# Performance work log

Hardware: AMD Instinct MI355X
Metric: run time of the kernel (lower is better)

## Reference

```python
"""Hybrid bidirectional encoder layer (parallel head groups, Hymba-style).

Inputs:
  x : (BATCH, SEQ, D_MODEL) residual stream
  p : (DEPTH, BATCH, SEQ, 256) per-layer input embeddings
  plus per-layer parameters stacked along a leading DEPTH axis.
Output:
  (BATCH, SEQ, D_MODEL)

Per layer:
  hn = RMSNorm_pre(h)
  [u_s | z_s | q | k | v | z_n] = hn @ W_in          (one combined projection)
  SSM head groups : bidirectional S5 (32 groups x 16 ch, 64-dim complex diagonal
                    state per group, ZOH), + D*u, GELU, half-GLU, * SiLU(z_s)
  NA heads        : 2-D neighbourhood attention on a (ROWS x 64) token grid,
                    window min(8,ROWS) x 16 clamped at borders, learned 2-D
                    relative position bias, * SiLU(z_n)
  h = h + RMSNorm_post(concat(ssm, na) @ W_out)
  h = h + sigmoid(h @ W_pg) * RMSNorm(p[i] @ W_ple)
"""
import math
import jax, jax.numpy as jnp
from jax import lax

D_MODEL = 1024
BATCH = 4
SEQ = 8192
DEPTH = 1

D_PLE = 256
GRID_W = 64
D_SSM = 512
SSM_GROUP = 16
N_SSM_GROUPS = D_SSM // SSM_GROUP
SSM_STATE = 64
DT_MIN = 1e-3
DT_MAX = 1e-1
D_NA = 512
NA_HEADS = 8
NA_HEAD_DIM = D_NA // NA_HEADS
NA_ROWS_MAX = 8
NA_COLS = 16
D_MIX = D_SSM + D_NA
D_IN_PROJ = 2 * D_SSM + 4 * D_NA
EPS = 1e-6


def rms_norm(x, gain):
    xf = x.astype(jnp.float32)
    y = xf * lax.rsqrt(jnp.mean(xf * xf, axis=-1, keepdims=True) + EPS)
    return (y * gain.astype(jnp.float32)).astype(x.dtype)


def _complex_linear_combine(left, right):
    a1r, a1i, b1r, b1i = left
    a2r, a2i, b2r, b2i = right
    return (a2r * a1r - a2i * a1i,
            a2r * a1i + a2i * a1r,
            a2r * b1r - a2i * b1i + b2r,
            a2r * b1i + a2i * b1r + b2i)


def s5_bidirectional(u, a_re, a_im, log_dt, b_re, b_im, c_re, c_im, d):
    """u: (B, L, D_SSM). a_*: (2, G, P); log_dt: (2, G); b_*: (2, G, P, H);
    c_*: (2, G, H, P); d: (G, H). Returns (B, L, D_SSM) float32."""
    f32 = jnp.float32
    bsz, seqlen, _ = u.shape
    uf = u.astype(f32).reshape(bsz, seqlen, N_SSM_GROUPS, SSM_GROUP)
    y = uf * d.astype(f32)
    for direction in range(2):
        ar = a_re[direction].astype(f32)
        ai = a_im[direction].astype(f32)
        dt = jnp.exp(log_dt[direction].astype(f32))[:, None]
        mag = jnp.exp(dt * ar)
        abar_re = mag * jnp.cos(dt * ai)
        abar_im = mag * jnp.sin(dt * ai)
        num_re = abar_re - 1.0
        num_im = abar_im
        denom = ar * ar + ai * ai
        coef_re = (num_re * ar + num_im * ai) / denom
        coef_im = (num_im * ar - num_re * ai) / denom
        br = b_re[direction].astype(f32)
        bi = b_im[direction].astype(f32)
        bbar_re = coef_re[..., None] * br - coef_im[..., None] * bi
        bbar_im = coef_re[..., None] * bi + coef_im[..., None] * br
        bu_re = jnp.einsum('blgh,gph->blgp', uf, bbar_re)
        bu_im = jnp.einsum('blgh,gph->blgp', uf, bbar_im)
        shp = (1, seqlen, N_SSM_GROUPS, SSM_STATE)
        a_seq_re = jnp.broadcast_to(abar_re, shp)
        a_seq_im = jnp.broadcast_to(abar_im, shp)
        _, _, h_re, h_im = lax.associative_scan(
            _complex_linear_combine, (a_seq_re, a_seq_im, bu_re, bu_im),
            reverse=(direction == 1), axis=1)
        cr = c_re[direction].astype(f32)
        ci = c_im[direction].astype(f32)
        y = y + jnp.einsum('blgp,ghp->blgh', h_re, cr) - jnp.einsum('blgp,ghp->blgh', h_im, ci)
    return y.reshape(bsz, seqlen, D_SSM)


def neighborhood_attention_2d(q, k, v, rpb):
    """q, k, v: (B, L, D_NA); rpb: (NA_HEADS, 2*NA_ROWS_MAX-1, 2*NA_COLS-1).
    Tokens on a (ROWS, GRID_W) grid; each query attends to a kh x NA_COLS
    window of neighbours clamped inside the grid. Returns (B, L, D_NA)."""
    f32 = jnp.float32
    bsz, seqlen, _ = q.shape
    rows = seqlen // GRID_W
    kh = min(NA_ROWS_MAX, rows)
    shp = (bsz, rows, GRID_W, NA_HEADS, NA_HEAD_DIM)
    q = q.reshape(shp)
    k = k.reshape(shp)
    v = v.reshape(shp)
    r = jnp.arange(rows)
    row_start = jnp.clip(r - kh // 2, 0, rows - kh)
    row_idx = row_start[:, None] + jnp.arange(kh)[None, :]
    k_blk = k[:, row_idx]
    v_blk = v[:, row_idx]
    c = jnp.arange(GRID_W)
    col_start = jnp.clip(c - NA_COLS // 2, 0, GRID_W - NA_COLS)
    col_in = (c[None, :] >= col_start[:, None]) & (c[None, :] < col_start[:, None] + NA_COLS)
    dr = row_idx - r[:, None] + (NA_ROWS_MAX - 1)
    dc = jnp.clip(c[None, :] - c[:, None] + (NA_COLS - 1), 0, 2 * NA_COLS - 2)
    bias = rpb.astype(f32)[:, dr[:, None, :, None], dc[None, :, None, :]]
    scale = NA_HEAD_DIM ** -0.5
    scores = jnp.einsum('brqhd,brikhd->bhrqik', q, k_blk,
                        preferred_element_type=f32) * scale + bias
    scores = jnp.where(col_in[:, None, :], scores, jnp.finfo(f32).min)
    probs = jax.nn.softmax(scores, axis=(-2, -1))
    out = jnp.einsum('bhrqik,brikhd->brqhd', probs.astype(v.dtype), v_blk)
    return out.reshape(bsz, seqlen, D_NA)


def setup_inputs(seed: int = 0) -> dict:
    key = jax.random.key(seed)
    ks = jax.random.split(key, 24)
    f32 = jnp.float32
    G, P, H = N_SSM_GROUPS, SSM_STATE, SSM_GROUP
    nrm = lambda kk, shape, s: jax.random.normal(kk, shape, f32) * s
    n_idx = jnp.arange(P, dtype=f32)
    return {
        "x": nrm(ks[0], (BATCH, SEQ, D_MODEL), 1.0),
        "p": nrm(ks[1], (DEPTH, BATCH, SEQ, D_PLE), 1.0),
        "norm_pre": 1.0 + nrm(ks[2], (DEPTH, D_MODEL), 0.02),
        "norm_post": 1.0 + nrm(ks[3], (DEPTH, D_MODEL), 0.02),
        "w_in": nrm(ks[4], (DEPTH, D_MODEL, D_IN_PROJ), D_MODEL ** -0.5),
        "ssm_a_re": -0.5 + nrm(ks[5], (DEPTH, 2, G, P), 0.01),
        "ssm_a_im": math.pi * n_idx + nrm(ks[6], (DEPTH, 2, G, P), 0.01),
        "ssm_log_dt": jax.random.uniform(ks[7], (DEPTH, 2, G), f32,
                                         minval=math.log(DT_MIN), maxval=math.log(DT_MAX)),
        "ssm_b_re": nrm(ks[8], (DEPTH, 2, G, P, H), H ** -0.5),
        "ssm_b_im": nrm(ks[9], (DEPTH, 2, G, P, H), H ** -0.5),
        "ssm_c_re": nrm(ks[10], (DEPTH, 2, G, H, P), P ** -0.5),
        "ssm_c_im": nrm(ks[11], (DEPTH, 2, G, H, P), P ** -0.5),
        "ssm_d": nrm(ks[12], (DEPTH, G, H), 1.0),
        "w_glu": nrm(ks[13], (DEPTH, D_SSM, D_SSM), D_SSM ** -0.5),
        "b_glu": nrm(ks[14], (DEPTH, D_SSM), 0.01),
        "na_rpb": nrm(ks[15], (DEPTH, NA_HEADS, 2 * NA_ROWS_MAX - 1, 2 * NA_COLS - 1), 0.02),
        "w_out": nrm(ks[16], (DEPTH, D_MIX, D_MODEL), D_MIX ** -0.5),
        "w_ple": nrm(ks[17], (DEPTH, D_PLE, D_MODEL), D_PLE ** -0.5),
        "ple_norm": 1.0 + nrm(ks[18], (DEPTH, D_MODEL), 0.02),
        "w_ple_gate": nrm(ks[19], (DEPTH, D_MODEL, D_MODEL), D_MODEL ** -0.5),
    }


def reference(x, p, norm_pre, norm_post, w_in, ssm_a_re, ssm_a_im, ssm_log_dt,
              ssm_b_re, ssm_b_im, ssm_c_re, ssm_c_im, ssm_d, w_glu, b_glu,
              na_rpb, w_out, w_ple, ple_norm, w_ple_gate):
    h = x
    splits = [D_SSM, 2 * D_SSM, 2 * D_SSM + D_NA, 2 * D_SSM + 2 * D_NA, 2 * D_SSM + 3 * D_NA]
    for i in range(DEPTH):
        hn = rms_norm(h, norm_pre[i])
        proj = hn @ w_in[i]
        u_s, z_s, q, k, v, z_n = jnp.split(proj, splits, axis=-1)
        y_s = s5_bidirectional(u_s, ssm_a_re[i], ssm_a_im[i], ssm_log_dt[i],
                               ssm_b_re[i], ssm_b_im[i], ssm_c_re[i], ssm_c_im[i], ssm_d[i])
        y_s = jax.nn.gelu(y_s.astype(hn.dtype))
        y_s = y_s * jax.nn.sigmoid(y_s @ w_glu[i] + b_glu[i])
        y_s = y_s * jax.nn.silu(z_s)
        y_n = neighborhood_attention_2d(q, k, v, na_rpb[i]) * jax.nn.silu(z_n)
        mix = jnp.concatenate([y_s, y_n], axis=-1) @ w_out[i]
        h = h + rms_norm(mix, norm_post[i])
        e = rms_norm(p[i] @ w_ple[i], ple_norm[i])
        h = h + jax.nn.sigmoid(h @ w_ple_gate[i]) * e
    return h
```

## Files before the change

### kernel.hip

```cpp
#include <hip/hip_runtime.h>
#include <hip/hip_cooperative_groups.h>
#include <stdint.h>
#include <stdio.h>
namespace cg = cooperative_groups;

#ifndef MK_MULTI
#define MK_MULTI 0
#endif

typedef unsigned short bf16_t;
typedef short bf16x8 __attribute__((ext_vector_type(8)));
typedef float f32x4 __attribute__((ext_vector_type(4)));
typedef unsigned u32x4 __attribute__((ext_vector_type(4)));
typedef unsigned u32x2 __attribute__((ext_vector_type(2)));

constexpr int T = 32768, DM = 1024, SEQ = 8192, DPLE = 256, DIN = 3072;
constexpr int LC = 64;
constexpr int NCH = T / LC;
constexpr int CPB = SEQ / LC;
constexpr int KU = LC * 16;
constexpr int NS = 256;
constexpr int KA = KU + NS;
constexpr float EPS = 1e-6f;

constexpr size_t MB = 1ull << 20;
constexpr size_t OFF_XN = 0;
constexpr size_t OFF_MIXIN = OFF_XN;
constexpr size_t OFF_PB = OFF_XN + 64 * MB;
constexpr size_t OFF_WIN = OFF_PB + 16 * MB;
constexpr size_t OFF_WGLU = OFF_WIN + 6 * MB;
constexpr size_t OFF_WOUT = OFF_WGLU + 1 * MB;
constexpr size_t OFF_WPLE = OFF_WOUT + 2 * MB;
constexpr size_t OFF_WPG = OFF_WPLE + 1 * MB;
constexpr size_t OFF_UA = OFF_WPG + 2 * MB;
constexpr size_t OFF_ZS = OFF_UA + 40 * MB;
constexpr size_t OFF_Q = OFF_ZS + 32 * MB;
constexpr size_t OFF_K = OFF_Q + 32 * MB;
constexpr size_t OFF_VT = OFF_K + 32 * MB;
constexpr size_t OFF_ZN = OFF_VT + 32 * MB;
constexpr size_t OFF_MIX = OFF_Q;
constexpr size_t OFF_HB = OFF_VT;
constexpr size_t OFF_LAM = OFF_ZN + 32 * MB;
constexpr size_t OFF_BBAR = OFF_LAM + 3 * MB;
constexpr size_t OFF_KTAB = OFF_BBAR + 1 * MB;
constexpr size_t OFF_TQ = OFF_KTAB + 4 * MB;
constexpr size_t OFF_ERAW = OFF_TQ;
constexpr size_t OFF_PM = OFF_TQ + 80 * MB;
constexpr size_t OFF_S = OFF_PM + 16 * MB;
constexpr size_t OFF_YS = OFF_S + 16 * MB;
constexpr size_t OFF_SS = OFF_YS + 32 * MB;
constexpr size_t OFF_ESS = OFF_SS + 2 * MB;
constexpr size_t OFF_RSTD = OFF_ESS + 2 * MB;
constexpr size_t OFF_BAR = OFF_RSTD + 1 * MB;
constexpr size_t WS_END = OFF_BAR + 1 * MB;

#define TID ((int)(threadIdx.x & 255))
struct Params {
    const float *x, *p, *norm_pre, *norm_post, *w_in, *a_re, *a_im, *log_dt, *b_re, *b_im, *c_re, *c_im, *ssm_d, *w_glu, *b_glu, *rpb, *w_out, *w_ple, *ple_norm, *w_pg;
    float* out;
    unsigned char* ws;
};

__device__ __forceinline__ unsigned pk2(float lo, float hi) { unsigned r; asm("v_cvt_pk_bf16_f32 %0, %1, %2" : "=v"(r) : "v"(lo), "v"(hi)); return r; }
__device__ __forceinline__ float bflo(unsigned w) { return __uint_as_float(w << 16); }
__device__ __forceinline__ float bfhi(unsigned w) { return __uint_as_float(w & 0xffff0000u); }
__device__ __forceinline__ void store_bf4(bf16_t* p, f32x4 v) { u32x2 w; w.x = pk2(v[0], v[1]); w.y = pk2(v[2], v[3]); *(u32x2*)p = w; }
__device__ __forceinline__ f32x4 load_bf4(const bf16_t* p) { u32x2 w = *(const u32x2*)p; f32x4 v; v[0] = bflo(w.x); v[1] = bfhi(w.x); v[2] = bflo(w.y); v[3] = bfhi(w.y); return v; }
__device__ __forceinline__ float sigmoidf_(float v) { return 1.f / (1.f + __expf(-v)); }
__device__ __forceinline__ float gelu_tanh(float v) { const float u = 0.7978845608028654f * (v + 0.044715f * v * v * v); const float th = 1.f - 2.f / (__expf(2.f * u) + 1.f); return 0.5f * v * (1.f + th); }

constexpr int LDS_BYTES = 131072;
namespace pg8 {
#define PG8_LAS __attribute__((address_space(3)))
constexpr int BM = 256, BK = 64, HALF = 128, HTB = HALF * BK * 2  , STAGE_BYTES = 8 * HTB;
__host__ __device__ __forceinline__ int lds_byte(int r, int c) { const int st = (r >> 4) * 2 + (c >> 5), rr = r & 15, cc = c & 31, ob = rr * 64 + cc * 2; return st * 1024 + (ob ^ (((ob >> 9) & 1) << 5)); }
__host__ __device__ __forceinline__ void stage_rc(int b, int& R, int& C) { const int st = b / 1024, sb = b % 1024, swz = sb ^ (((sb >> 9) & 1) << 5); R = (st >> 1) * 16 + swz / 64; C = (st & 1) * 32 + (swz % 64) / 2; }
__host__ __device__ __forceinline__ int perm32(int rho) { const int n = rho >> 4, i = rho & 15; return 8 * (i >> 2) + 4 * n + (i & 3); }
struct Unit { int pm, pn; };
struct Gemm { const bf16_t* A; const bf16_t* Bt; int lda, K; };
struct Order {
    int rank, R, n_x, nn, n0, m0;
    __device__ __forceinline__ bool next(int i, Unit& u) const { const int l = rank + R * i; if (l >= n_x) return false; u.pn = n0 + l % nn; u.pm = m0 + l / nn; return true; }
    __device__ __forceinline__ void a_ready(const Unit&) const {}
    __device__ __forceinline__ void done(const Unit&) const {}
};
template <class Epi, class Sched, bool ALIGN_EPI = false, bool SP2 = false>
__device__ __forceinline__ void gemm_phase(PG8_LAS unsigned char* lds, const Gemm g, const Sched& S, const Epi& E) {
    const int tid = threadIdx.x, wid = __builtin_amdgcn_readfirstlane(tid >> 6), lane = tid & 63, wr = wid >> 2, wc = wid & 3, fr = lane & 15, fq = lane >> 4;
    const int K = g.K, nt = K / BK;
    unsigned voffA[2], voffB[2];
#pragma unroll
    for (int i = 0; i < 2; ++i) { int R, C; stage_rc(tid * 16 + i * 8192, R, C); const int Rb = Epi::PERM ? ((R & ~31) + perm32(R & 31)) : R;
        voffA[i] = (unsigned)(R * g.lda + C) * 2u; voffB[i] = (unsigned)(Rb * K + C) * 2u; }
    const size_t kstep = (size_t)(BK * 2);
    const size_t hstep = (size_t)HALF * K * 2, hstepA = (size_t)HALF * g.lda * 2;
    const size_t tstep = 2 * hstep, tstepA = 2 * hstepA;
    const unsigned ldsw = (unsigned)wid * 1024u;
    const int aoff = lds_byte(wr * 64 + fr, fq * 8), boff = lds_byte(wc * 32 + fr, fq * 8);
#define PG8_SA(b, h) (((b) * 2 + (h)) * HTB)
#define PG8_SB(b, h) ((4 + (b) * 2 + (h)) * HTB)
#define PG8_STAGE(bufoff, gbase, voff) do { _Pragma("unroll") for (int _i = 0; _i < 2; ++_i) \
        __builtin_amdgcn_global_load_lds((const unsigned*)((const char*)(gbase) + (voff)[_i]), (PG8_LAS unsigned*)(lds + (bufoff) + ldsw + _i * 8192), 16, 0, 0); } while (0)
#define PG8_LDA(dst, b, h) do { _Pragma("unroll") for (int m = 0; m < 4; ++m) _Pragma("unroll") for (int k = 0; k < 2; ++k) dst[m][k] = *(const PG8_LAS bf16x8*)(lds + PG8_SA(b, h) + aoff + m * 2048 + k * 1024); } while (0)
#define PG8_LDB(dst, b, h) do { _Pragma("unroll") for (int n = 0; n < 2; ++n) _Pragma("unroll") for (int k = 0; k < 2; ++k) dst[n][k] = *(const PG8_LAS bf16x8*)(lds + PG8_SB(b, h) + boff + n * 2048 + k * 1024); } while (0)
#define PG8_MMA(ai, bj, At, Bt) do { __builtin_amdgcn_s_setprio(1); _Pragma("unroll") for (int m = 0; m < 4; ++m) _Pragma("unroll") for (int n = 0; n < 2; ++n) _Pragma("unroll") for (int k = 0; k < 2; ++k) \
        acc[ai][bj][m][n] = __builtin_amdgcn_mfma_f32_16x16x32_bf16(Bt[n][k], At[m][k], acc[ai][bj][m][n], 0, 0, 0); __builtin_amdgcn_s_setprio(0); } while (0)
#define PG8_WAIT_V(n) asm volatile("s_waitcnt vmcnt(" #n ")" ::: "memory")
#define PG8_WAIT_L(n) asm volatile("s_waitcnt lgkmcnt(" #n ")" ::: "memory")
#define PG8_BAR __builtin_amdgcn_s_barrier()
#define PG8_SCHED __builtin_amdgcn_sched_barrier(0)
    Unit cur, nxt; int ui = 0;
    if (!S.next(0, cur)) return;
    f32x4 acc[2][2][4][2];
#pragma unroll
    for (int a = 0; a < 2; ++a)
#pragma unroll
        for (int b = 0; b < 2; ++b)
#pragma unroll
            for (int m = 0; m < 4; ++m)
#pragma unroll
                for (int n = 0; n < 2; ++n) acc[a][b][m][n] = (f32x4){0.f, 0.f, 0.f, 0.f};
    bf16x8 At[4][2], B0[2][2], B1[2][2];
    const char* cA = (const char*)g.A + (size_t)cur.pm * tstepA; const char* cB = (const char*)g.Bt + (size_t)cur.pn * tstep;
    S.a_ready(cur);
    if constexpr (SP2) {
        PG8_STAGE(PG8_SB(0, 0), cB, voffB); PG8_STAGE(PG8_SB(0, 1), cB + hstep, voffB); PG8_STAGE(PG8_SA(0, 0), cA, voffA); PG8_STAGE(PG8_SA(0, 1), cA + hstepA, voffA);
        if (wr == 1) PG8_BAR;
        PG8_WAIT_V(2); PG8_BAR;
        PG8_STAGE(PG8_SB(1, 0), cB + kstep, voffB); PG8_STAGE(PG8_SA(1, 0), cA + kstep, voffA); PG8_STAGE(PG8_SB(1, 1), cB + hstep + kstep, voffB);
        PG8_WAIT_V(6); PG8_BAR;
    } else {
        PG8_STAGE(PG8_SB(0, 0), cB, voffB); PG8_STAGE(PG8_SA(0, 0), cA, voffA); PG8_STAGE(PG8_SB(0, 1), cB + hstep, voffB); PG8_STAGE(PG8_SA(0, 1), cA + hstepA, voffA);
        if (wr == 1) PG8_BAR;
        PG8_WAIT_V(4); PG8_BAR;
        PG8_STAGE(PG8_SB(1, 0), cB + kstep, voffB); PG8_STAGE(PG8_SA(1, 0), cA + kstep, voffA); PG8_STAGE(PG8_SB(1, 1), cB + hstep + kstep, voffB);
        PG8_WAIT_V(6); PG8_BAR;
    }
    for (;;) {
        const bool has_next = S.next(ui + 1, nxt);
        const char* nA = has_next ? (const char*)g.A + (size_t)nxt.pm * tstepA : cA; const char* nB = has_next ? (const char*)g.Bt + (size_t)nxt.pn * tstep : cB;
        for (int t = 0; t < nt; t += 2) {
            const bool last = (t == nt - 2);
            const char* a1 = cA + (size_t)(t + 1) * kstep;
            const char* a2 = last ? nA : cA + (size_t)(t + 2) * kstep; const char* b2 = last ? nB : cB + (size_t)(t + 2) * kstep;
            const char* a3 = a2 + kstep; const char* b3 = b2 + kstep;
            if (last && has_next) S.a_ready(nxt);
            if constexpr (SP2) {
            PG8_LDB(B0, 0, 0); PG8_LDB(B1, 0, 1); PG8_SCHED; PG8_LDA(At, 0, 0); PG8_STAGE(PG8_SA(1, 1), a1 + hstepA, voffA);
            PG8_WAIT_V(8); PG8_WAIT_L(0); PG8_BAR; PG8_MMA(0, 0, At, B0); PG8_MMA(0, 1, At, B1); PG8_BAR; PG8_SCHED;
            PG8_LDA(At, 0, 1); PG8_STAGE(PG8_SB(0, 0), b2, voffB); PG8_STAGE(PG8_SB(0, 1), b2 + hstep, voffB); PG8_STAGE(PG8_SA(0, 0), a2, voffA);
            PG8_WAIT_V(8); PG8_WAIT_L(0); PG8_BAR; PG8_MMA(1, 0, At, B0); PG8_MMA(1, 1, At, B1); PG8_BAR; PG8_SCHED;
            PG8_LDB(B0, 1, 0); PG8_LDB(B1, 1, 1); PG8_SCHED; PG8_LDA(At, 1, 0); PG8_STAGE(PG8_SA(0, 1), a2 + hstepA, voffA);
            PG8_WAIT_V(8); PG8_WAIT_L(0); PG8_BAR; PG8_MMA(0, 0, At, B0); PG8_MMA(0, 1, At, B1); PG8_BAR; PG8_SCHED;
            PG8_LDA(At, 1, 1); PG8_STAGE(PG8_SB(1, 0), b3, voffB); PG8_STAGE(PG8_SB(1, 1), b3 + hstep, voffB); PG8_STAGE(PG8_SA(1, 0), a3, voffA);
            PG8_WAIT_V(8); PG8_WAIT_L(0); PG8_BAR; PG8_MMA(1, 0, At, B0); PG8_MMA(1, 1, At, B1); PG8_BAR; PG8_SCHED;
            } else {
            PG8_LDB(B0, 0, 0); PG8_SCHED; PG8_LDA(At, 0, 0); PG8_STAGE(PG8_SA(1, 1), a1 + hstepA, voffA);
            PG8_WAIT_L(8); PG8_BAR; PG8_WAIT_L(0); PG8_MMA(0, 0, At, B0); PG8_BAR; PG8_SCHED;
            PG8_LDB(B1, 0, 1); PG8_STAGE(PG8_SB(0, 0), b2, voffB);
            PG8_BAR; PG8_WAIT_L(0); PG8_MMA(0, 1, At, B1); PG8_BAR;
            PG8_LDA(At, 0, 1); PG8_STAGE(PG8_SA(0, 0), a2, voffA);
            PG8_BAR; PG8_WAIT_L(0); PG8_MMA(1, 0, At, B0); PG8_BAR; PG8_SCHED;
            PG8_STAGE(PG8_SB(0, 1), b2 + hstep, voffB);
            PG8_WAIT_V(6); PG8_BAR; PG8_MMA(1, 1, At, B1); PG8_BAR;
            PG8_LDB(B0, 1, 0); PG8_SCHED; PG8_LDA(At, 1, 0); PG8_STAGE(PG8_SA(0, 1), a2 + hstepA, voffA);
            PG8_WAIT_L(8); PG8_BAR; PG8_WAIT_L(0); PG8_MMA(0, 0, At, B0); PG8_BAR; PG8_SCHED;
            PG8_LDB(B1, 1, 1); PG8_STAGE(PG8_SB(1, 0), b3, voffB);
            PG8_BAR; PG8_WAIT_L(0); PG8_MMA(0, 1, At, B1); PG8_BAR;
            PG8_LDA(At, 1, 1); PG8_STAGE(PG8_SA(1, 0), a3, voffA);
            PG8_BAR; PG8_WAIT_L(0); PG8_MMA(1, 0, At, B0); PG8_BAR; PG8_SCHED;
            PG8_STAGE(PG8_SB(1, 1), b3 + hstep, voffB);
            PG8_WAIT_V(6); PG8_BAR; PG8_MMA(1, 1, At, B1); PG8_BAR;
            }
        }
        if constexpr (ALIGN_EPI) { if (wr == 0) PG8_BAR; }
        if constexpr (!Epi::AFTER_DRAIN) { E(acc, cur, wr, wc, fr, fq); S.done(cur); }
        if (!has_next) break;
#pragma unroll
        for (int a = 0; a < 2; ++a)
#pragma unroll
            for (int b = 0; b < 2; ++b)
#pragma unroll
                for (int m = 0; m < 4; ++m)
#pragma unroll
                    for (int n = 0; n < 2; ++n) acc[a][b][m][n] = (f32x4){0.f, 0.f, 0.f, 0.f};
        cur = nxt; cA = nA; cB = nB; ++ui;
        if constexpr (ALIGN_EPI) { if (wr == 1) PG8_BAR; }
    }
    PG8_WAIT_V(0);
    if constexpr (!ALIGN_EPI) { if (wr == 0) PG8_BAR; }
    PG8_BAR;
    if constexpr (Epi::AFTER_DRAIN) { E.fused(acc, cur, wr, wc, fr, fq, lds, wid, lane); S.done(cur); }
#undef PG8_SA
#undef PG8_SB
#undef PG8_STAGE
#undef PG8_LDA
#undef PG8_LDB
#undef PG8_MMA
#undef PG8_WAIT_V
#undef PG8_WAIT_L
#undef PG8_BAR
#undef PG8_SCHED
}
}

#define EPI_ROWS(...) _Pragma("unroll") for (int ai = 0; ai < 2; ++ai) _Pragma("unroll") for (int m = 0; m < 4; ++m) { const int row = u.pm * 256 + ai * 128 + wr * 64 + m * 16 + fr; __VA_ARGS__ asm volatile("" ::: "memory"); }
#define EPI_COLS(...) _Pragma("unroll") for (int bj = 0; bj < 2; ++bj) _Pragma("unroll") for (int n = 0; n < 2; ++n) { const int col = u.pn * 256 + bj * 128 + wc * 32 + n * 16 + fq * 4; const f32x4 v = acc[ai][bj][m][n]; __VA_ARGS__ }
typedef f32x4 acc_t[2][2][4][2];
struct EpiInProj {
    static constexpr bool PERM = false, AFTER_DRAIN = false;
    unsigned char* ws;
    __device__ __forceinline__ void operator()(const acc_t& acc, const pg8::Unit& u, int wr, int wc, int fr, int fq) const {
        const int sec = (u.pn * 256) >> 9;
        EPI_ROWS( const int t = row; EPI_COLS( const int nn = col & 511;
            if (sec == 0) { const int g = nn >> 4, hh = nn & 15, ch = t / LC, j = t % LC; store_bf4((bf16_t*)(ws + OFF_UA) + ((size_t)(g * NCH + ch)) * KA + j * 16 + hh, v); }
            else if (sec == 1) store_bf4((bf16_t*)(ws + OFF_ZS) + (size_t)t * 512 + nn, v);
            else if (sec == 2) store_bf4((bf16_t*)(ws + OFF_Q) + (size_t)t * 512 + nn, v * 0.125f);
            else if (sec == 3) store_bf4((bf16_t*)(ws + OFF_K) + (size_t)t * 512 + nn, v);
            else if (sec == 4) { const int b = t >> 13, l = t & 8191; bf16_t* vt = (bf16_t*)(ws + OFF_VT) + ((size_t)(b * 512 + nn)) * SEQ + l; const unsigned w0 = pk2(v[0], v[1]), w1 = pk2(v[2], v[3]);
                vt[0] = (bf16_t)(w0 & 0xffff); vt[SEQ] = (bf16_t)(w0 >> 16); vt[2 * SEQ] = (bf16_t)(w1 & 0xffff); vt[3 * SEQ] = (bf16_t)(w1 >> 16); }
            else store_bf4((bf16_t*)(ws + OFF_ZN) + (size_t)t * 512 + nn, v); ) )
    }
};
struct EpiS {
// ... 126 lines not shown
        }
        r -= U_X;
        {
            const size_t e0 = (size_t)r * 2048 + tid * 8; const f32x4 a = *(const f32x4*)(P.p + e0), b = *(const f32x4*)(P.p + e0 + 4);
            u32x4 w; w.x = pk2(a[0], a[1]); w.y = pk2(a[2], a[3]); w.z = pk2(b[0], b[1]); w.w = pk2(b[2], b[3]);
            *(u32x4*)((bf16_t*)(P.ws + OFF_PB) + e0) = w;
        }
    }
}

__device__ __forceinline__ void tq_unit(const Params& P, int u) {
    static_assert(LC == 64, "tq_unit / pm_unit thread maps assume 64-token chunks");
    const int g = u / LC, i = u % LC, tid = TID;
    const float* ktab = (const float*)(P.ws + OFF_KTAB); const float2* lampow = (const float2*)(P.ws + OFF_LAM); bf16_t* tq = (bf16_t*)(P.ws + OFF_TQ);
    const int h2 = (tid & 7) * 2;
#pragma unroll
    for (int half = 0; half < 2; ++half) {
        const int j = (tid >> 3) + 32 * half;
        const int ma = i > j ? i - j : 0, mb = j > i ? j - i : 0;
        const float wa = i >= j ? 1.f : 0.f, wb = j >= i ? 1.f : 0.f;
        const float* kf = ktab + ((size_t)((0 * 32 + g) * 64 + ma)) * 256 + h2; const float* kb = ktab + ((size_t)((1 * 32 + g) * 64 + mb)) * 256 + h2;
        float2 a[16], b[16];
#pragma unroll
        for (int h = 0; h < 16; ++h) { a[h] = *(const float2*)(kf + h * 16); b[h] = *(const float2*)(kb + h * 16); }
#pragma unroll
        for (int h = 0; h < 16; ++h) {
            float v0 = wa * a[h].x + wb * b[h].x, v1 = wa * a[h].y + wb * b[h].y;
            if (i == j) { const float dd = P.ssm_d[g * 16 + h]; v0 += (h == h2 ? dd : 0.f); v1 += (h == h2 + 1 ? dd : 0.f); }
            *(unsigned*)(tq + ((size_t)(g * KU + i * 16 + h)) * KA + j * 16 + h2) = pk2(v0, v1);
        }
    }
    {
        const int pn = tid & 127, dir = pn >> 6, p = pn & 63, m = dir == 0 ? i + 1 : LC - i;
        const float2 l = lampow[((size_t)((dir * 32 + g) * 64 + p)) * 65 + m];
        float cr[8], ci[8];
#pragma unroll
        for (int it = 0; it < 8; ++it) { const int h = it * 2 + (tid >> 7); cr[it] = P.c_re[((dir * 32 + g) * 16 + h) * 64 + p]; ci[it] = P.c_im[((dir * 32 + g) * 16 + h) * 64 + p]; }
#pragma unroll
        for (int it = 0; it < 8; ++it) { const int h = it * 2 + (tid >> 7);
            *(unsigned*)(tq + ((size_t)(g * KU + i * 16 + h)) * KA + KU + dir * 128 + p * 2) = pk2(cr[it] * l.x - ci[it] * l.y, -(cr[it] * l.y + ci[it] * l.x)); }
    }
}
__device__ __forceinline__ void pm_unit(const Params& P, int u) {
    const int g = u >> 4, rg = u & 15, tid = TID;
    const float2* lampow = (const float2*)(P.ws + OFF_LAM); const float2* bbar = (const float2*)(P.ws + OFF_BBAR); bf16_t* pm = (bf16_t*)(P.ws + OFF_PM);
    const int h2 = (tid & 7) * 2;
#pragma unroll 4
    for (int q = 0; q < 8; ++q) {
        const int pidx = rg * 8 + q, dir = pidx >> 6, p = pidx & 63;
        const f32x4 bq = *(const f32x4*)(bbar + ((size_t)((dir * 32 + g) * 64 + p)) * 16 + h2);
#pragma unroll
        for (int half = 0; half < 2; ++half) {
            const int j = (tid >> 3) + 32 * half, m = dir == 0 ? LC - 1 - j : j;
            const float2 l = lampow[((size_t)((dir * 32 + g) * 64 + p)) * 65 + m];
            bf16_t* dst = pm + ((size_t)(g * NS + 2 * pidx)) * KU + j * 16 + h2;
            *(unsigned*)dst = pk2(l.x * bq[0] - l.y * bq[1], l.x * bq[2] - l.y * bq[3]);
            *(unsigned*)(dst + KU) = pk2(l.x * bq[1] + l.y * bq[0], l.x * bq[3] + l.y * bq[2]);
        }
    }
}
__device__ __forceinline__ void phase1(const Params& P, int bid, int nb, unsigned char* lds) {
    constexpr int U_TQ = 32 * LC, U_PM = 32 * 16;
    const int xcd = bid & 7, rank = bid >> 3, R = nb >> 3;
    {
        const pg8::Gemm g{(const bf16_t*)(P.ws + OFF_XN), (const bf16_t*)(P.ws + OFF_WIN), 1024, 1024};
        const pg8::Order S{rank, R, 192, 6, (xcd & 1) * 6, (xcd >> 1) * 32}; const EpiInProj E{P.ws};
        pg8::gemm_phase<EpiInProj, pg8::Order, true, true>((PG8_LAS unsigned char*)lds, g, S, E);
    }
    const int vb = bid * 2 + (threadIdx.x >> 8), nvb = nb * 2;
    for (int u = vb; u < U_TQ + U_PM; u += nvb) {
        if (u < U_TQ) tq_unit(P, u);
        else pm_unit(P, u - U_TQ);
    }
}

__device__ __forceinline__ void na_unit(const Params& P, int u, float* ldsf) {
    const int tid = TID, lane = tid & 63, cb = tid >> 6, fr = lane & 15, fq = lane >> 4;
    const int r = u & 127, head = (u >> 7) & 7, b = u >> 10;
    const bf16_t* q = (const bf16_t*)(P.ws + OFF_Q); const bf16_t* k = (const bf16_t*)(P.ws + OFF_K); const bf16_t* vt = (const bf16_t*)(P.ws + OFF_VT); const bf16_t* zn = (const bf16_t*)(P.ws + OFF_ZN);
    bf16_t* mixin = (bf16_t*)(P.ws + OFF_MIXIN);
    for (int i = tid; i < 15 * 31; i += 256) ldsf[i] = P.rpb[head * 15 * 31 + i];
    const int rs = min(max(r - 4, 0), 120);
    const int cw0 = cb == 0 ? 0 : (cb == 1 ? 8 : (cb == 2 ? 24 : 32));
    const int c = cb * 16 + fr, cs = min(max(c - 8, 0), 48);
    const size_t tq = (size_t)b * SEQ + r * 64 + c;
    const bf16x8 qf0 = *(const bf16x8*)(q + tq * 512 + head * 64 + fq * 8), qf1 = *(const bf16x8*)(q + tq * 512 + head * 64 + 32 + fq * 8);
    f32x4 s[16];
    const int kcol = cw0 + (fr >> 2) * 8 + (fr & 3);
    const bf16_t* kbase = k + ((size_t)b * SEQ + rs * 64 + kcol) * 512 + head * 64 + fq * 8;
#pragma unroll
    for (int hf = 0; hf < 2; ++hf) {
        bf16x8 k0[8], k1[8];
#pragma unroll
        for (int t = 0; t < 8; ++t) { const int tt = hf * 8 + t; const bf16_t* kp = kbase + ((size_t)(tt >> 1) * 64 + (tt & 1) * 4) * 512; k0[t] = *(const bf16x8*)kp; k1[t] = *(const bf16x8*)(kp + 32); }
#pragma unroll
        for (int t = 0; t < 8; ++t) {
            f32x4 z = (f32x4){0.f, 0.f, 0.f, 0.f};
            z = __builtin_amdgcn_mfma_f32_16x16x32_bf16(k0[t], qf0, z, 0, 0, 0);
            z = __builtin_amdgcn_mfma_f32_16x16x32_bf16(k1[t], qf1, z, 0, 0, 0);
            s[hf * 8 + t] = z;
        }
    }
    __syncthreads();
    float mx = -3.0e38f;
#pragma unroll
    for (int t = 0; t < 16; ++t) {
        const int i = t >> 1, odd = t & 1, dr = rs + i - r + 7;
#pragma unroll
        for (int e = 0; e < 4; ++e) {
            const int ck = cw0 + fq * 8 + odd * 4 + e; const bool valid = (ck >= cs) && (ck < cs + 16);
            const int dc = min(max(ck - c + 15, 0), 30);
            const float bv = ldsf[dr * 31 + dc];
            const float sv = valid ? s[t][e] + bv : -3.0e38f;
            s[t][e] = sv; mx = fmaxf(mx, sv);
        }
    }
    mx = fmaxf(mx, __shfl_xor(mx, 16)); mx = fmaxf(mx, __shfl_xor(mx, 32));
    float l = 0.f;
#pragma unroll
    for (int t = 0; t < 16; ++t)
#pragma unroll
        for (int e = 0; e < 4; ++e) { const float pv = __expf(s[t][e] - mx); s[t][e] = pv; l += pv; }
    l += __shfl_xor(l, 16); l += __shfl_xor(l, 32);
    f32x4 o[4];
#pragma unroll
    for (int dt = 0; dt < 4; ++dt) o[dt] = (f32x4){0.f, 0.f, 0.f, 0.f};
    const bf16_t* vbase = vt + ((size_t)(b * 512 + head * 64 + fr)) * SEQ + rs * 64 + cw0 + fq * 8;
#pragma unroll
    for (int k2 = 0; k2 < 4; ++k2) {
        bf16x8 vf[2][4];
#pragma unroll
        for (int kk = 0; kk < 2; ++kk)
#pragma unroll
            for (int dt = 0; dt < 4; ++dt) vf[kk][dt] = *(const bf16x8*)(vbase + (size_t)dt * 16 * SEQ + (k2 * 2 + kk) * 64);
#pragma unroll
        for (int kk = 0; kk < 2; ++kk) {
            const int kq = k2 * 2 + kk;
            u32x4 pw; pw.x = pk2(s[2 * kq][0], s[2 * kq][1]); pw.y = pk2(s[2 * kq][2], s[2 * kq][3]); pw.z = pk2(s[2 * kq + 1][0], s[2 * kq + 1][1]); pw.w = pk2(s[2 * kq + 1][2], s[2 * kq + 1][3]);
            const bf16x8 pf = __builtin_bit_cast(bf16x8, pw);
#pragma unroll
            for (int dt = 0; dt < 4; ++dt) o[dt] = __builtin_amdgcn_mfma_f32_16x16x32_bf16(vf[kk][dt], pf, o[dt], 0, 0, 0);
        }
    }
    const float inv = 1.f / l;
#pragma unroll
    for (int dt = 0; dt < 4; ++dt) {
        const int d0 = head * 64 + dt * 16 + fq * 4; const f32x4 z = load_bf4(zn + tq * 512 + d0); f32x4 ov;
#pragma unroll
        for (int e = 0; e < 4; ++e) ov[e] = o[dt][e] * inv * z[e] * sigmoidf_(z[e]);
        store_bf4(mixin + tq * 1024 + 512 + d0, ov);
    }
    __syncthreads();
}
__device__ __forceinline__ void phase2(const Params& P, int bid, int nb, unsigned char* lds) {
    const int xcd = bid & 7, rank = bid >> 3, R = nb >> 3;
    for (int l = rank; l < 8; l += R) {
        const int mt = l & 1, g = xcd + 8 * (l >> 1);
        const pg8::Gemm gm{(const bf16_t*)(P.ws + OFF_UA) + (size_t)g * NCH * KA, (const bf16_t*)(P.ws + OFF_PM) + (size_t)g * NS * KU, KA, KU};
        const pg8::Order S{0, 1, 1, 1, 0, mt}; const EpiS E{(float*)(P.ws + OFF_S) + (size_t)g * NCH * NS};
        pg8::gemm_phase<EpiS, pg8::Order, true, true>((PG8_LAS unsigned char*)lds, gm, S, E);
    }
    const int half = threadIdx.x >> 8, vrank = rank * 2 + half, VR = R * 2;
    for (int l = vrank; l < 512; l += VR) na_unit(P, xcd * 512 + l, (float*)(lds + half * 65536));
}

__device__ __forceinline__ void phase3(const Params& P, int bid, int nb) {
    const float2* lampow = (const float2*)(P.ws + OFF_LAM); const float2* S = (const float2*)(P.ws + OFF_S); bf16_t* ua = (bf16_t*)(P.ws + OFF_UA);
    const int vb = bid * 2 + (threadIdx.x >> 8), nvb = nb * 2;
    for (int sidx = vb * 256 + TID; sidx < 4 * 2 * 32 * 64; sidx += nvb * 256) {
        const int p = sidx & 63, g = (sidx >> 6) & 31, dir = (sidx >> 11) & 1, b = sidx >> 12;
        const float2 L = lampow[((size_t)((dir * 32 + g) * 64 + p)) * 65 + LC];
        float hr = 0.f, hi = 0.f;
        const float2* Sp = S + ((size_t)(g * NCH + b * CPB)) * (NS / 2) + dir * 64 + p;
        bf16_t* up = ua + ((size_t)(g * NCH + b * CPB)) * KA + KU + dir * 128 + p * 2;
        for (int cb0 = 0; cb0 < CPB; cb0 += 16) {
            float2 sv[16];
#pragma unroll
            for (int uu = 0; uu < 16; ++uu) { const int c = dir == 0 ? cb0 + uu : CPB - 1 - (cb0 + uu); sv[uu] = Sp[(size_t)c * (NS / 2)]; }
#pragma unroll
            for (int uu = 0; uu < 16; ++uu) {
                const int c = dir == 0 ? cb0 + uu : CPB - 1 - (cb0 + uu);
                *(unsigned*)(up + (size_t)c * KA) = pk2(hr, hi);
                const float tr = L.x * hr - L.y * hi + sv[uu].x; hi = L.x * hi + L.y * hr + sv[uu].y; hr = tr;
            }
        }
    }
}

__device__ __forceinline__ void phase4(const Params& P, int bid, int nb, unsigned char* lds) {
    const int xcd = bid & 7, rank = bid >> 3, R = nb >> 3;
    for (int l = rank; l < 32; l += R) {
        const int mt = l & 1, nt = (l >> 1) & 3, g = xcd + 8 * (l >> 3);
        const pg8::Gemm gm{(const bf16_t*)(P.ws + OFF_UA) + (size_t)g * NCH * KA, (const bf16_t*)(P.ws + OFF_TQ) + (size_t)g * KU * KA, KA, KA};
        const pg8::Order S{0, 1, 1, 1, nt, mt}; const EpiY E{(bf16_t*)(P.ws + OFF_YS), g};
        pg8::gemm_phase<EpiY, pg8::Order, true, true>((PG8_LAS unsigned char*)lds, gm, S, E);
    }
}
__device__ __forceinline__ void phase5(const Params& P, int bid, int nb, unsigned char* lds) {
    const int xcd = bid & 7, rank = bid >> 3, R = nb >> 3;
    const pg8::Gemm g{(const bf16_t*)(P.ws + OFF_YS), (const bf16_t*)(P.ws + OFF_WGLU), 512, 512};
    const pg8::Order S{rank, R, 32, 2, 0, xcd * 16};
    const EpiGlu E{(const bf16_t*)(P.ws + OFF_YS), (const bf16_t*)(P.ws + OFF_ZS), P.b_glu, (bf16_t*)(P.ws + OFF_MIXIN)};
    pg8::gemm_phase<EpiGlu, pg8::Order, true, true>((PG8_LAS unsigned char*)lds, g, S, E);
}
__device__ __forceinline__ void phase6(const Params& P, int bid, int nb, unsigned char* lds) {
    const int xcd = bid & 7, rank = bid >> 3, R = nb >> 3;
    const pg8::Order S{rank, R, 64, 4, 0, xcd * 16};
    {
        const pg8::Gemm g{(const bf16_t*)(P.ws + OFF_MIXIN), (const bf16_t*)(P.ws + OFF_WOUT), 1024, 1024};
        const EpiStoreSS E{(bf16_t*)(P.ws + OFF_MIX), (float*)(P.ws + OFF_SS)};
        pg8::gemm_phase<EpiStoreSS, pg8::Order, true, true>((PG8_LAS unsigned char*)lds, g, S, E);
    }
    {
        const pg8::Gemm g{(const bf16_t*)(P.ws + OFF_PB), (const bf16_t*)(P.ws + OFF_WPLE), 256, 256};
        const EpiStoreSS E{(bf16_t*)(P.ws + OFF_ERAW), (float*)(P.ws + OFF_ESS)};
        pg8::gemm_phase<EpiStoreSS, pg8::Order, true, true>((PG8_LAS unsigned char*)lds, g, S, E);
    }
}
__device__ __forceinline__ void phase7(const Params& P, int bid, int nb) {
    const int tid = TID, lane = tid & 63, wid = tid >> 6;
    const float* ss = (const float*)(P.ws + OFF_SS); const float* ess = (const float*)(P.ws + OFF_ESS); float* rstd = (float*)(P.ws + OFF_RSTD);
    const bf16_t* mix = (const bf16_t*)(P.ws + OFF_MIX); bf16_t* hb = (bf16_t*)(P.ws + OFF_HB);
    const int vb = bid * 2 + (threadIdx.x >> 8), nvb = nb * 2;
    for (int u = vb; u < T / 8; u += nvb) {
        const int t = u * 8 + wid * 2;
        const int tl = t + (lane >> 5), l5 = lane & 31;
        f32x4 xv[8], mv[8];
#pragma unroll
        for (int j = 0; j < 8; ++j) { const size_t off = (size_t)(t + (j >> 2)) * 1024 + lane * 4 + 256 * (j & 3); xv[j] = *(const f32x4*)(P.x + off); mv[j] = load_bf4(mix + off); }
        float v = l5 < 16 ? ss[(size_t)tl * 16 + l5] : ess[(size_t)tl * 16 + l5 - 16];
        v += __shfl_xor(v, 1); v += __shfl_xor(v, 2); v += __shfl_xor(v, 4); v += __shfl_xor(v, 8);
        const float rp0 = rsqrtf(__shfl(v, 0) * (1.f / 1024.f) + EPS), re0 = rsqrtf(__shfl(v, 16) * (1.f / 1024.f) + EPS);
        const float rp1 = rsqrtf(__shfl(v, 32) * (1.f / 1024.f) + EPS), re1 = rsqrtf(__shfl(v, 48) * (1.f / 1024.f) + EPS);
        if (lane == 0) { rstd[t] = rp0; rstd[T + t] = re0; rstd[t + 1] = rp1; rstd[T + t + 1] = re1; }
#pragma unroll
        for (int j = 0; j < 8; ++j) {
            const int n = lane * 4 + 256 * (j & 3); const size_t off = (size_t)(t + (j >> 2)) * 1024 + n; const float rp = (j >> 2) ? rp1 : rp0;
            const f32x4 gp = *(const f32x4*)(P.norm_post + n); f32x4 h;
#pragma unroll
            for (int e = 0; e < 4; ++e) h[e] = xv[j][e] + mv[j][e] * rp * gp[e];
            store_bf4(hb + off, h);
        }
    }
}
__device__ __forceinline__ void phase8(const Params& P, int bid, int nb, unsigned char* lds) {
    const int xcd = bid & 7, rank = bid >> 3, R = nb >> 3;
    const pg8::Gemm g{(const bf16_t*)(P.ws + OFF_HB), (const bf16_t*)(P.ws + OFF_WPG), 1024, 1024};
    const pg8::Order S{rank, R, 64, 4, 0, xcd * 16};
    const EpiFinal E{(const bf16_t*)(P.ws + OFF_HB), (const bf16_t*)(P.ws + OFF_ERAW), (const float*)(P.ws + OFF_RSTD), P.ple_norm, P.out};
    pg8::gemm_phase<EpiFinal, pg8::Order, true, true>((PG8_LAS unsigned char*)lds, g, S, E);
}

#define XB_TMO      128
#define XB_XCNT(j)  (256  + 64 * (j))
#define XB_XSUB(j)  (1280 + 64 * (j))
#define XB_XGEN(j)  (2304 + 64 * (j))
#define XB_TOP      3328
#define XB_TOPGEN   3392
#define XCD_BAR_WORDS 3456
#define XB_SPIN_CAP (1u << 20)
#define LAS __attribute__((address_space(3)))
__device__ __forceinline__ unsigned xb_ld(unsigned* p)              { return __hip_atomic_load(p, __ATOMIC_RELAXED, __HIP_MEMORY_SCOPE_AGENT); }
__device__ __forceinline__ unsigned xb_add(unsigned* p, unsigned v) { return __hip_atomic_fetch_add(p, v, __ATOMIC_RELAXED, __HIP_MEMORY_SCOPE_AGENT); }
__device__ __forceinline__ unsigned xb_xcc_id() { return (unsigned)__builtin_amdgcn_s_getreg((3 << 11) | 20) & 0xFu; }
#define XB_SPIN(cond, bar) do { unsigned _sp = 0; while (cond) { __builtin_amdgcn_s_sleep(1); \
    if ((++_sp & 255u) == 0u) { if (xb_ld(&(bar)[XB_TMO])) break; if (_sp > XB_SPIN_CAP) { atomicAdd(&(bar)[XB_TMO], 1u); break; } } } } while (0)
struct XcdBarrier { unsigned* bar; unsigned x; volatile LAS unsigned* st; };
__device__ __forceinline__ XcdBarrier xcd_barrier_post(unsigned* bar, volatile LAS unsigned* st) {
    XcdBarrier b; b.bar = bar; b.x = xb_xcc_id(); b.st = st;
    if (threadIdx.x == 0) (void)xb_add(&bar[XB_XCNT(b.x)], 1u);
    return b;
}
__device__ __forceinline__ void xcd_barrier_complete(unsigned* bar, unsigned x, unsigned& nloc, unsigned& nx) {
    const unsigned G = gridDim.x * gridDim.y * gridDim.z;
    unsigned sum, cnt, mine, sp = 0u;
    for (;;) {
        sum = 0u; cnt = 0u; mine = 0u;
#pragma unroll
        for (unsigned j = 0; j < 16; ++j) { const unsigned c = xb_ld(&bar[XB_XCNT(j)]); sum += c; cnt += (c > 0u) ? 1u : 0u; mine = (j == x) ? c : mine; }
        if (sum == G) break;
        __builtin_amdgcn_s_sleep(1);
        if ((++sp & 255u) == 0u) { if (xb_ld(&bar[XB_TMO])) break; if (sp > XB_SPIN_CAP) { atomicAdd(&bar[XB_TMO], 1u); break; } }
    }
    nloc = mine > 0u ? mine : 1u; nx = cnt > 0u ? cnt : 1u;
}
__device__ __forceinline__ void xcd_barrier(const XcdBarrier& b) {
    asm volatile("s_waitcnt vmcnt(0)" ::: "memory");
    __syncthreads();
    if (threadIdx.x == 0) {
        unsigned* bar = b.bar;
        __builtin_amdgcn_s_waitcnt(0);
        unsigned nloc = b.st[0], nx = b.st[1];
        if (nloc == 0u) { xcd_barrier_complete(bar, b.x, nloc, nx); b.st[0] = nloc; b.st[1] = nx; }
        const unsigned old = xb_add(&bar[XB_XSUB(b.x)], 1u);
        const unsigned gen = old / nloc;
        if (old + 1u == (gen + 1u) * nloc) {
            __builtin_amdgcn_fence(__ATOMIC_RELEASE, "agent");
            asm volatile("s_waitcnt vmcnt(0)" ::: "memory");
            const unsigned og = xb_add(&bar[XB_TOP], 1u);
            const unsigned tg = og / nx;
            if (og + 1u == (tg + 1u) * nx) xb_add(&bar[XB_TOPGEN], 1u);
            else XB_SPIN(xb_ld(&bar[XB_TOPGEN]) == tg, bar);
            __builtin_amdgcn_fence(__ATOMIC_ACQUIRE, "agent");
            xb_add(&bar[XB_XGEN(b.x)], 1u);
            asm volatile("s_waitcnt vmcnt(0)" ::: "memory");
        } else {
            XB_SPIN(xb_ld(&bar[XB_XGEN(b.x)]) == gen, bar);
            __builtin_amdgcn_fence(__ATOMIC_ACQUIRE, "agent");
            asm volatile("s_waitcnt vmcnt(0)" ::: "memory");
        }
    }
    __syncthreads();
}

extern __shared__ __attribute__((aligned(16))) unsigned char dyn_lds[];

// ... 72 lines not shown
```

Baseline: 960.6 us.

## Restructure neighbourhood attention into block-wide units with rolling K/V row ring in LDS

```diff
diff --git a/kernel.hip b/kernel.hip
--- a/kernel.hip
+++ b/kernel.hip
@@ -69,7 +69,7 @@
 __device__ __forceinline__ float sigmoidf_(float v) { return 1.f / (1.f + __expf(-v)); }
 __device__ __forceinline__ float gelu_tanh(float v) { const float u = 0.7978845608028654f * (v + 0.044715f * v * v * v); const float th = 1.f - 2.f / (__expf(2.f * u) + 1.f); return 0.5f * v * (1.f + th); }
 
-constexpr int LDS_BYTES = 131072;
+constexpr int LDS_BYTES = 18 * 8192 + 2048;
 namespace pg8 {
 #define PG8_LAS __attribute__((address_space(3)))
 constexpr int BM = 256, BK = 64, HALF = 128, HTB = HALF * BK * 2  , STAGE_BYTES = 8 * HTB;
@@ -502,6 +502,100 @@
     }
     __syncthreads();
 }
+constexpr int NA_KOFF = 0, NA_VOFF = 9 * 8192, NA_BOFF = 18 * 8192, NA_LDS = NA_BOFF + 2048;
+__device__ __forceinline__ void na_block(const Params& P, int unit, unsigned char* lds) {
+    const int tid = threadIdx.x, lane = tid & 63, w = tid >> 6, qrow = w >> 2, cb = w & 3, fr = lane & 15, fq = lane >> 4;
+    const int seg = unit & 7, head = (unit >> 3) & 7, b = unit >> 6;
+    const bf16_t* q = (const bf16_t*)(P.ws + OFF_Q); const bf16_t* k = (const bf16_t*)(P.ws + OFF_K); const bf16_t* vt = (const bf16_t*)(P.ws + OFF_VT); const bf16_t* zn = (const bf16_t*)(P.ws + OFF_ZN);
+    bf16_t* mixin = (bf16_t*)(P.ws + OFF_MIXIN);
+    float* bias = (float*)(lds + NA_BOFF);
+    do { asm volatile("s_waitcnt vmcnt(0) lgkmcnt(0)" ::: "memory"); __syncthreads(); } while (0);
+    for (int i = tid; i < 15 * 31; i += 512) bias[i] = P.rpb[head * 15 * 31 + i];
+    const int st_r = tid >> 3, st_c = tid & 7;
+    const int ksw = st_r * 128 + ((st_c ^ (((st_r >> 1) & 1) | (((st_r >> 3) & 3) << 1))) * 16);
+    const int vsw = st_r * 128 + ((st_c ^ (st_r & 7)) * 16);
+    const bf16_t* kst = k + ((size_t)b * SEQ + st_r) * 512 + head * 64 + st_c * 8;
+    const bf16_t* vst = vt + ((size_t)(b * 512 + head * 64 + st_r)) * SEQ + st_c * 8;
+    const int cw0 = cb == 0 ? 0 : (cb == 1 ? 8 : (cb == 2 ? 24 : 32));
+    const int c = cb * 16 + fr, cs = min(max(c - 8, 0), 48);
+    const int kcol = cw0 + (fr >> 2) * 8 + (fr & 3);
+    const int sK = ((kcol >> 1) & 1) | (((kcol >> 3) & 3) << 1);
+    const int kfo0 = kcol * 128 + ((fq ^ sK) * 16), kfo1 = kcol * 128 + (((4 + fq) ^ sK) * 16);
+    const int vfo = fr * 128 + ((((cw0 >> 3) + fq) ^ (fr & 7)) * 16);
+    int res_hi = -1;
+    for (int p = 0; p < 8; ++p) {
+        const int r0 = seg * 16 + 2 * p;
+        const int lo = min(max(r0 - 4, 0), 120), hi = min(max(r0 - 3, 0), 120) + 7;
+        const int first_new = max(lo, res_hi + 1);
+        do { asm volatile("s_waitcnt vmcnt(0) lgkmcnt(0)" ::: "memory"); __syncthreads(); } while (0);
+        for (int kr0 = first_new; kr0 <= hi; kr0 += 3) {
+            u32x4 kv[3], vv[3];
+#pragma unroll
+            for (int j = 0; j < 3; ++j) { const int kr = min(kr0 + j, hi); kv[j] = *(const u32x4*)(kst + (size_t)kr * 64 * 512); vv[j] = *(const u32x4*)(vst + kr * 64); }
+#pragma unroll
+            for (int j = 0; j < 3; ++j) { const int slot = min(kr0 + j, hi) % 9; *(u32x4*)(lds + NA_KOFF + slot * 8192 + ksw) = kv[j]; *(u32x4*)(lds + NA_VOFF + slot * 8192 + vsw) = vv[j]; }
+        }
+        res_hi = hi;
+        const int r = r0 + qrow, rs = min(max(r - 4, 0), 120);
+        const size_t tq = (size_t)b * SEQ + r * 64 + c;
+        const bf16x8 qf0 = *(const bf16x8*)(q + tq * 512 + head * 64 + fq * 8), qf1 = *(const bf16x8*)(q + tq * 512 + head * 64 + 32 + fq * 8);
+        f32x4 zg[4];
+#pragma unroll
+        for (int dt = 0; dt < 4; ++dt) zg[dt] = load_bf4(zn + tq * 512 + head * 64 + dt * 16 + fq * 4);
+        do { asm volatile("s_waitcnt vmcnt(0) lgkmcnt(0)" ::: "memory"); __syncthreads(); } while (0);
+        f32x4 s[16];
+#pragma unroll
+        for (int t = 0; t < 16; ++t) {
+            const int slot = (rs + (t >> 1)) % 9; const unsigned char* kb = lds + NA_KOFF + slot * 8192 + (t & 1) * 4 * 128;
+            const bf16x8 k0 = *(const bf16x8*)(kb + kfo0), k1 = *(const bf16x8*)(kb + kfo1);
+            f32x4 z = (f32x4){0.f, 0.f, 0.f, 0.f};
+            z = __builtin_amdgcn_mfma_f32_16x16x32_bf16(k0, qf0, z, 0, 0, 0);
+            z = __builtin_amdgcn_mfma_f32_16x16x32_bf16(k1, qf1, z, 0, 0, 0);
+            s[t] = z;
+        }
+        float mx = -3.0e38f;
+#pragma unroll
+        for (int t = 0; t < 16; ++t) {
+            const int i = t >> 1, odd = t & 1, dr = rs + i - r + 7;
+#pragma unroll
+            for (int e = 0; e < 4; ++e) {
+                const int ck = cw0 + fq * 8 + odd * 4 + e; const bool valid = (ck >= cs) && (ck < cs + 16);
+                const int dc = min(max(ck - c + 15, 0), 30);
+                const float bv = bias[dr * 31 + dc];
+                const float sv = valid ? s[t][e] + bv : -3.0e38f;
+                s[t][e] = sv; mx = fmaxf(mx, sv);
+            }
+        }
+        mx = fmaxf(mx, __shfl_xor(mx, 16)); mx = fmaxf(mx, __shfl_xor(mx, 32));
+        float l = 0.f;
+#pragma unroll
+        for (int t = 0; t < 16; ++t)
+#pragma unroll
+            for (int e = 0; e < 4; ++e) { const float pv = __expf(s[t][e] - mx); s[t][e] = pv; l += pv; }
+        l += __shfl_xor(l, 16); l += __shfl_xor(l, 32);
+        f32x4 o[4];
+#pragma unroll
+        for (int dt = 0; dt < 4; ++dt) o[dt] = (f32x4){0.f, 0.f, 0.f, 0.f};
+#pragma unroll
+        for (int kq = 0; kq < 8; ++kq) {
+            u32x4 pw; pw.x = pk2(s[2 * kq][0], s[2 * kq][1]); pw.y = pk2(s[2 * kq][2], s[2 * kq][3]); pw.z = pk2(s[2 * kq + 1][0], s[2 * kq + 1][1]); pw.w = pk2(s[2 * kq + 1][2], s[2 * kq + 1][3]);
+            const bf16x8 pf = __builtin_bit_cast(bf16x8, pw);
+            const unsigned char* vb = lds + NA_VOFF + ((rs + kq) % 9) * 8192 + vfo;
+#pragma unroll
+            for (int dt = 0; dt < 4; ++dt) { const bf16x8 vf = *(const bf16x8*)(vb + dt * 16 * 128); o[dt] = __builtin_amdgcn_mfma_f32_16x16x32_bf16(vf, pf, o[dt], 0, 0, 0); }
+        }
+        const float inv = 1.f / l;
+#pragma unroll
+        for (int dt = 0; dt < 4; ++dt) {
+            const int d0 = head * 64 + dt * 16 + fq * 4; const f32x4 z = zg[dt]; f32x4 ov;
+#pragma unroll
+            for (int e = 0; e < 4; ++e) ov[e] = o[dt][e] * inv * z[e] * sigmoidf_(z[e]);
+            store_bf4(mixin + tq * 1024 + 512 + d0, ov);
+        }
+        do { asm volatile("s_waitcnt vmcnt(0) lgkmcnt(0)" ::: "memory"); __syncthreads(); } while (0);
+    }
+    do { asm volatile("s_waitcnt vmcnt(0) lgkmcnt(0)" ::: "memory"); __syncthreads(); } while (0);
+}
 __device__ __forceinline__ void phase2(const Params& P, int bid, int nb, unsigned char* lds) {
     const int xcd = bid & 7, rank = bid >> 3, R = nb >> 3;
     for (int l = rank; l < 8; l += R) {
@@ -510,8 +604,7 @@
         const pg8::Order S{0, 1, 1, 1, 0, mt}; const EpiS E{(float*)(P.ws + OFF_S) + (size_t)g * NCH * NS};
         pg8::gemm_phase<EpiS, pg8::Order, true, true>((PG8_LAS unsigned char*)lds, gm, S, E);
     }
-    const int half = threadIdx.x >> 8, vrank = rank * 2 + half, VR = R * 2;
-    for (int l = vrank; l < 512; l += VR) na_unit(P, xcd * 512 + l, (float*)(lds + half * 65536));
+    for (int l = rank; l < 32; l += R) na_block(P, xcd * 32 + l, lds);
 }
 
 __device__ __forceinline__ void phase3(const Params& P, int bid, int nb) {
```

New measurement: 878.2 us. 8.6% less time.
